# Performance work log

Measured on AMD Instinct MI355X. Metric: run time of the kernel, lower is better.

The kernel has to match this reference:

```python
"""Hybrid autoregressive decoder trunk of DEPTH layers.
Each layer: RMSNorm -> one combined input projection whose columns are split between
  (a) Mamba-2 SSD head group (z gate, x/B/C with depthwise causal conv, dt; chunked SSD scan; gated RMSNorm)
  (b) multi-scale causal pooling head group (4 channel groups, trailing means over 2/4/8/16 positions minus the token,
      per-group linear map, per-channel scale)
-> concatenation over head groups -> one output projection -> residual add;
RMSNorm -> gated MLP with a width-3 causal depthwise conv between up-projection and activation -> residual add;
per-layer input embedding p[i] projected to D_MODEL, times a sigmoid gate from the normalised residual -> residual add.
Final RMSNorm.
Inputs: x (BATCH, SEQ, D_MODEL), p (DEPTH, BATCH, SEQ, D_PLE), per-layer parameters stacked on a leading DEPTH axis.
Output: (BATCH, SEQ, D_MODEL).
"""
import math
import jax, jax.numpy as jnp
from jax import lax

D_MODEL = 1024
BATCH = 2
SEQ = 16384
DEPTH = 4

D_PLE = 256
SSD_WIDTH = 512
SSD_HEAD_DIM = 64
SSD_HEADS = SSD_WIDTH // SSD_HEAD_DIM
SSD_GROUPS = 2
SSD_STATE = 128
SSD_CONV = 4
SSD_CHUNK = 128
SSD_XBC = SSD_WIDTH + 2 * SSD_GROUPS * SSD_STATE
POOL_WINDOWS = (2, 4, 8, 16)
POOL_WIDTH = D_MODEL - SSD_WIDTH
POOL_GROUP = POOL_WIDTH // len(POOL_WINDOWS)
D_MIX = SSD_WIDTH + POOL_WIDTH
D_IN_PROJ = SSD_WIDTH + SSD_XBC + SSD_HEADS + POOL_WIDTH
D_FF = 2816
FFN_CONV = 3
EPS = 1e-6


def rmsnorm(x, g):
    xf = x.astype(jnp.float32)
    y = xf * lax.rsqrt(jnp.mean(xf * xf, axis=-1, keepdims=True) + EPS)
    return (y * g.astype(jnp.float32)).astype(x.dtype)


def causal_dwconv(x, w, b):
    k_taps = w.shape[0]
    s = x.shape[1]
    xp = jnp.pad(x, ((0, 0), (k_taps - 1, 0), (0, 0)))
    out = b + xp[:, 0:s] * w[0]
    for k in range(1, k_taps):
        out = out + xp[:, k:k + s] * w[k]
    return out


def segsum_exp(a):
    q = a.shape[-1]
    cs = jnp.cumsum(a, axis=-1)
    diff = cs[..., :, None] - cs[..., None, :]
    mask = jnp.tril(jnp.ones((q, q), dtype=bool))
    return jnp.exp(jnp.where(mask, diff, -jnp.inf))


def ssd_scan(x, dt, A, B, C):
    b, l, h, p = x.shape
    g, n = B.shape[-2:]
    e = h // g
    q = SSD_CHUNK
    c = l // q
    X = (x * dt[..., None]).reshape(b, c, q, g, e, p)
    a = (dt * A).reshape(b, c, q, g, e).transpose(0, 3, 4, 1, 2)
    Bc = B.reshape(b, c, q, g, n)
    Cc = C.reshape(b, c, q, g, n)
    a_cs = jnp.cumsum(a, axis=-1)
    CB = jnp.einsum('bclgn,bcsgn->bgcls', Cc, Bc)
    M = CB[:, :, None] * segsum_exp(a)
    y_diag = jnp.einsum('bgecls,bcsgep->bclgep', M, X)
    decay_states = jnp.exp(a_cs[..., -1:] - a_cs).transpose(0, 3, 4, 1, 2)
    states = jnp.einsum('bclgn,bclgep->bcgepn', Bc, X * decay_states[..., None])
    chunk_decay = jnp.exp(a_cs[..., -1])

    def step(s, inp):
        dec, st = inp
        return s * dec[..., None, None] + st, s

    init = jnp.zeros((b, g, e, p, n), jnp.float32)
    _, prev = lax.scan(step, init, (jnp.moveaxis(chunk_decay, -1, 0), jnp.moveaxis(states, 1, 0)))
    y_off = jnp.einsum('bclgn,cbgepn->bclgep', Cc, prev) * jnp.exp(a_cs).transpose(0, 3, 4, 1, 2)[..., None]
    return (y_diag + y_off).reshape(b, l, h, p)


def ssd_branch(z, xbc, dt_raw, conv_w, conv_b, dt_bias, a_log, d_skip, norm_g):
    b, s, _ = z.shape
    f32 = jnp.float32
    xbc = jax.nn.silu(causal_dwconv(xbc, conv_w, conv_b))
    xs, Bm, Cm = jnp.split(xbc, [SSD_WIDTH, SSD_WIDTH + SSD_GROUPS * SSD_STATE], axis=-1)
    dt = jax.nn.softplus(dt_raw.astype(f32) + dt_bias.astype(f32))
    A = -jnp.exp(a_log.astype(f32))
    xh = xs.astype(f32).reshape(b, s, SSD_HEADS, SSD_HEAD_DIM)
    y = ssd_scan(xh, dt, A,
                 Bm.astype(f32).reshape(b, s, SSD_GROUPS, SSD_STATE),
                 Cm.astype(f32).reshape(b, s, SSD_GROUPS, SSD_STATE))
    y = y + xh * d_skip.astype(f32)[:, None]
    y = y.reshape(b, s, SSD_WIDTH) * jax.nn.silu(z.astype(f32))
    gs = SSD_WIDTH // SSD_GROUPS
    y = rmsnorm(y.reshape(b, s, SSD_GROUPS, gs), norm_g.reshape(SSD_GROUPS, gs))
    return y.reshape(b, s, SSD_WIDTH).astype(z.dtype)


def pool_branch(u, pool_w, pool_scale):
    b, s, _ = u.shape
    f32 = jnp.float32
    uf = u.astype(f32).reshape(b, s, len(POOL_WINDOWS), POOL_GROUP)
    cs = jnp.cumsum(uf, axis=1)
    pos = jnp.arange(1, s + 1, dtype=f32)
    outs = []
    for gi, w in enumerate(POOL_WINDOWS):
        c = cs[:, :, gi]
        lag = jnp.pad(c, ((0, 0), (w, 0), (0, 0)))[:, :s]
        mean = (c - lag) / jnp.minimum(pos, float(w))[:, None]
        outs.append(mean - uf[:, :, gi])
    pooled = jnp.stack(outs, axis=2)
    mixed = jnp.einsum('bsgc,gcd->bsgd', pooled, pool_w.astype(f32))
    return (mixed.reshape(b, s, POOL_WIDTH) * pool_scale.astype(f32)).astype(u.dtype)


def conv_ffn(h, w_up, conv_w, conv_b, w_down):
    up = causal_dwconv(h @ w_up, conv_w, conv_b)
    gate, val = jnp.split(up, 2, axis=-1)
    return (jax.nn.gelu(gate) * val) @ w_down


def setup_inputs(seed: int = 0) -> dict:
    key = jax.random.key(seed)
    ks = jax.random.split(key, 24)
    f32 = jnp.float32
    L = DEPTH

    def nrm(k, shape, scale):
        return jax.random.normal(k, shape, f32) * scale

    def gain(k, shape):
        return 1.0 + 0.02 * jax.random.normal(k, shape, f32)

    dt0 = jnp.exp(jax.random.uniform(ks[5], (L, SSD_HEADS), f32, math.log(1e-3), math.log(1e-1)))
    return {
        'x': jax.random.normal(ks[0], (BATCH, SEQ, D_MODEL), f32),
        'p': jax.random.normal(ks[1], (DEPTH, BATCH, SEQ, D_PLE), f32),
        'mix_norm_g': gain(ks[2], (L, D_MODEL)),
        'w_in': nrm(ks[3], (L, D_MODEL, D_IN_PROJ), D_MODEL ** -0.5),
        'ssd_conv_w': nrm(ks[4], (L, SSD_CONV, SSD_XBC), SSD_CONV ** -0.5),
        'ssd_conv_b': nrm(ks[6], (L, SSD_XBC), 0.02),
        'ssd_dt_bias': dt0 + jnp.log(-jnp.expm1(-dt0)),
        'ssd_a_log': jnp.log(jax.random.uniform(ks[7], (L, SSD_HEADS), f32, 1.0, 16.0)),
        'ssd_d': gain(ks[8], (L, SSD_HEADS)),
        'ssd_norm_g': gain(ks[9], (L, SSD_WIDTH)),
        'pool_w': nrm(ks[10], (L, len(POOL_WINDOWS), POOL_GROUP, POOL_GROUP), POOL_GROUP ** -0.5),
        'pool_scale': gain(ks[11], (L, POOL_WIDTH)),
        'w_out': nrm(ks[12], (L, D_MIX, D_MODEL), D_MIX ** -0.5),
        'ffn_norm_g': gain(ks[13], (L, D_MODEL)),
        'ffn_w_up': nrm(ks[14], (L, D_MODEL, 2 * D_FF), D_MODEL ** -0.5),
        'ffn_conv_w': nrm(ks[15], (L, FFN_CONV, 2 * D_FF), FFN_CONV ** -0.5),
        'ffn_conv_b': nrm(ks[16], (L, 2 * D_FF), 0.02),
        'ffn_w_down': nrm(ks[17], (L, D_FF, D_MODEL), D_FF ** -0.5),
        'ple_norm_g': gain(ks[18], (L, D_MODEL)),
        'ple_w_gate': nrm(ks[19], (L, D_MODEL, D_MODEL), D_MODEL ** -0.5),
        'ple_w_proj': nrm(ks[20], (L, D_PLE, D_MODEL), D_PLE ** -0.5),
        'final_norm_g': gain(ks[21], (D_MODEL,)),
    }


def reference(x, p, mix_norm_g, w_in, ssd_conv_w, ssd_conv_b, ssd_dt_bias, ssd_a_log, ssd_d, ssd_norm_g,
              pool_w, pool_scale, w_out, ffn_norm_g, ffn_w_up, ffn_conv_w, ffn_conv_b, ffn_w_down,
              ple_norm_g, ple_w_gate, ple_w_proj, final_norm_g):
    h = x
    splits = [SSD_WIDTH, SSD_WIDTH + SSD_XBC, SSD_WIDTH + SSD_XBC + SSD_HEADS]
    for i in range(DEPTH):
        proj = rmsnorm(h, mix_norm_g[i]) @ w_in[i]
        z, xbc, dt_raw, u = jnp.split(proj, splits, axis=-1)
        y_ssd = ssd_branch(z, xbc, dt_raw, ssd_conv_w[i], ssd_conv_b[i], ssd_dt_bias[i],
                           ssd_a_log[i], ssd_d[i], ssd_norm_g[i])
        y_pool = pool_branch(u, pool_w[i], pool_scale[i])
        h = h + jnp.concatenate([y_ssd, y_pool], axis=-1) @ w_out[i]
        h = h + conv_ffn(rmsnorm(h, ffn_norm_g[i]), ffn_w_up[i], ffn_conv_w[i], ffn_conv_b[i], ffn_w_down[i])
        h = h + (p[i] @ ple_w_proj[i]) * jax.nn.sigmoid(rmsnorm(h, ple_norm_g[i]) @ ple_w_gate[i])
    return rmsnorm(h, final_norm_g)
```

## Files before the change

kernel.hip:

```cpp
#include <hip/hip_runtime.h>
#include <hip/hip_cooperative_groups.h>
#include <cstdio>
#include <cstdint>
namespace cg = cooperative_groups;
namespace pg8 {
#define PG8_LAS __attribute__((address_space(3)))
typedef unsigned short bf16_t;
typedef short bf16x8 __attribute__((ext_vector_type(8)));
typedef float f32x4 __attribute__((ext_vector_type(4)));
typedef unsigned u32x4 __attribute__((ext_vector_type(4)));
constexpr int BM = 256, BK = 64, HALF = 128, HTB = HALF * BK * 2  , STAGE_BYTES = 8 * HTB, NXCD = 8, WGM = 8;

__host__ __device__ __forceinline__ int lds_byte(int r, int c) { const int st = (r >> 4) * 2 + (c >> 5), rr = r & 15, cc = c & 31, ob = rr * 64 + cc * 2; return st * 1024 + (ob ^ (((ob >> 9) & 1) << 5)); }
__host__ __device__ __forceinline__ void stage_rc(int b, int& R, int& C) { const int st = b / 1024, sb = b % 1024, swz = sb ^ (((sb >> 9) & 1) << 5); R = (st >> 1) * 16 + swz / 64; C = (st & 1) * 32 + (swz % 64) / 2; }
__host__ __device__ __forceinline__ int perm32(int rho) { const int n = rho >> 4, i = rho & 15; return 8 * (i >> 2) + 4 * n + (i & 3); }

struct Unit { int pm, pn; };
struct Gemm { const bf16_t* A; const bf16_t* Bt; int M, N, K; };

struct StaticOrder {
    int nM, nN, nwg, G, c;
    __host__ __device__ void init(int M, int N, int G_, int c_) { nM = M / BM; nN = N / BM; nwg = nM * nN; G = G_; c = c_; }
    __host__ __device__ bool next(int i, Unit& u) const {
        const long L = (long)i * G + c; if (L >= nwg) return false;
// ... 154 lines not shown
};

__device__ __forceinline__ float bf_lo(unsigned u) { return __uint_as_float(u << 16); }
__device__ __forceinline__ float bf_hi(unsigned u) { return __uint_as_float(u & 0xffff0000u); }
__device__ __forceinline__ float bf2f(bf16_t b) { return __uint_as_float(((unsigned)b) << 16); }
__device__ __forceinline__ bf16_t f2bf(float f) { return (bf16_t)(cvt_pk_bf16(f, 0.f) & 0xffffu); }
__device__ __forceinline__ float fast_sigmoid(float v) { return __builtin_amdgcn_rcpf(1.f + __builtin_amdgcn_exp2f(-1.4426950409f * v)); }
__device__ __forceinline__ float silu_f(float v) { return v * fast_sigmoid(v); }
__device__ __forceinline__ float gelu_tanh(float v) { const float t = v * (1.f + 0.044715f * v * v); return v * __builtin_amdgcn_rcpf(1.f + __builtin_amdgcn_exp2f(-2.302208198f * t)); }
__device__ __forceinline__ float softplus_f(float v) { return v > 20.f ? v : log1pf(__expf(v)); }
__device__ __forceinline__ float wave_sum(float v) {
#pragma unroll
    for (int o = 1; o < 64; o <<= 1) v += __shfl_xor(v, o);
    return v;
}
template <int CTRL> __device__ __forceinline__ float dppf(float v) { return __builtin_bit_cast(float, __builtin_amdgcn_update_dpp(0, __builtin_bit_cast(int, v), CTRL, 0xf, 0xf, true)); }
__device__ __forceinline__ float row_rstd(const float* ss, int row) {
    const f32x4* p = (const f32x4*)(ss + (size_t)row * 16);
    const f32x4 a = p[0], b = p[1], c = p[2], d = p[3];
    const float s = ((a.x + a.y) + (a.z + a.w)) + ((b.x + b.y) + (b.z + b.w)) + ((c.x + c.y) + (c.z + c.w)) + ((d.x + d.y) + (d.z + d.w));
    return rsqrtf(s * (1.f / 1024.f) + EPS);
}
__device__ __forceinline__ float row_rstd_coop(const float* ss, int row, int fq) {
    const f32x4 a = *(const f32x4*)(ss + (size_t)row * 16 + 4 * fq);
    float s = (a.x + a.y) + (a.z + a.w);
    s += __shfl_xor(s, 16); s += __shfl_xor(s, 32);
    return rsqrtf(s * (1.f / 1024.f) + EPS);
}
__device__ __forceinline__ void rstd8(const float* ss, int rbase, int fq, float (&rs)[2][4]) {
    f32x4 a[2][4];
#pragma unroll
    for (int ai = 0; ai < 2; ++ai)
#pragma unroll
        for (int m = 0; m < 4; ++m) a[ai][m] = *(const f32x4*)(ss + (size_t)(rbase + ai * 128 + m * 16) * 16 + 4 * fq);
#pragma unroll
    for (int ai = 0; ai < 2; ++ai)
#pragma unroll
        for (int m = 0; m < 4; ++m) { float s = (a[ai][m].x + a[ai][m].y) + (a[ai][m].z + a[ai][m].w); s += __shfl_xor(s, 16); s += __shfl_xor(s, 32); rs[ai][m] = rsqrtf(s * (1.f / 1024.f) + EPS); }
}
__device__ __forceinline__ void rstd4(const float* ss, int rbase, int fq, float (&rs)[4]) {
    f32x4 a[4];
#pragma unroll
    for (int m = 0; m < 4; ++m) a[m] = *(const f32x4*)(ss + (size_t)(rbase + m * 16) * 16 + 4 * fq);
#pragma unroll
    for (int m = 0; m < 4; ++m) { float s = (a[m].x + a[m].y) + (a[m].z + a[m].w); s += __shfl_xor(s, 16); s += __shfl_xor(s, 32); rs[m] = rsqrtf(s * (1.f / 1024.f) + EPS); }
}
#define LDS_FENCE() asm volatile("s_waitcnt lgkmcnt(0)" ::: "memory")

struct EpiIn {
    static constexpr bool PERM = true, AFTER_DRAIN = false;
    bf16_t* O; const LAS float* rsbuf; mutable int ne;
    __device__ __forceinline__ void operator()(const f32x4 (&acc)[2][2][4][2], const pg8::Unit& u, int wr, int wc, int fr, int fq) const {
        const int col0 = u.pn * 256 + wc * 32 + 8 * fq, rbase = u.pm * 256 + wr * 64 + fr;
        const LAS float* rp = rsbuf + (ne & 1) * 256 + wr * 64 + fr; ++ne;
#pragma unroll
        for (int ai = 0; ai < 2; ++ai)
#pragma unroll
            for (int m = 0; m < 4; ++m) {
                const int row = rbase + ai * 128 + m * 16; const float r1 = rp[ai * 128 + m * 16];
                bf16_t* rowp = O + (size_t)row * NPROJ + col0;
#pragma unroll
                for (int bj = 0; bj < 2; ++bj) { const f32x4 v0 = acc[ai][bj][m][0] * r1, v1 = acc[ai][bj][m][1] * r1;
                    u32x4 w; w.x = cvt_pk_bf16(v0[0], v0[1]); w.y = cvt_pk_bf16(v0[2], v0[3]); w.z = cvt_pk_bf16(v1[0], v1[1]); w.w = cvt_pk_bf16(v1[2], v1[3]);
                    *(u32x4*)(rowp + bj * 128) = w; } }
    }
};
struct EpiQ {
    static constexpr bool PERM = true, AFTER_DRAIN = false;
    bf16_t* O;
    __device__ __forceinline__ void operator()(const f32x4 (&acc)[2][2][4][2], const pg8::Unit& u, int wr, int wc, int fr, int fq) const {
        const int col0 = u.pn * 256 + wc * 32 + 8 * fq;
#pragma unroll
        for (int ai = 0; ai < 2; ++ai)
#pragma unroll
            for (int m = 0; m < 4; ++m) {
                const int row = u.pm * 256 + ai * 128 + wr * 64 + m * 16 + fr; bf16_t* rowp = O + (size_t)row * D + col0;
#pragma unroll
                for (int bj = 0; bj < 2; ++bj) { const f32x4 v0 = acc[ai][bj][m][0], v1 = acc[ai][bj][m][1];
                    u32x4 w; w.x = cvt_pk_bf16(v0[0], v0[1]); w.y = cvt_pk_bf16(v0[2], v0[3]); w.z = cvt_pk_bf16(v1[0], v1[1]); w.w = cvt_pk_bf16(v1[2], v1[3]);
                    *(u32x4*)(rowp + bj * 128) = w; } }
    }
};
template <bool GATE> struct EpiRes {
    static constexpr bool PERM = false, AFTER_DRAIN = false;
    const bf16_t* rin; bf16_t* hb; float* ssw; const float* ssr; const bf16_t* q;
    __device__ __forceinline__ void operator()(const f32x4 (&acc)[2][2][4][2], const pg8::Unit& u, int wr, int wc, int fr, int fq) const {
        constexpr int MB = GATE ? 2 : 4;
        const int col0 = u.pn * 256 + wc * 32 + 4 * fq, rbase = u.pm * 256 + wr * 64 + fr;
        float rs[2][4];
        if (GATE) rstd8(ssr, rbase, fq, rs);
#pragma unroll
        for (int ai = 0; ai < 2; ++ai)
#pragma unroll
            for (int mb = 0; mb < 4; mb += MB) {
                u32x2 hv[MB][4], qv[MB][4];
#pragma unroll
                for (int mm = 0; mm < MB; ++mm)
#pragma unroll
                    for (int c = 0; c < 4; ++c) { const size_t off = (size_t)(rbase + ai * 128 + (mb + mm) * 16) * D + col0 + (c >> 1) * 128 + (c & 1) * 16;
                        hv[mm][c] = *(const u32x2*)(rin + off); if (GATE) qv[mm][c] = *(const u32x2*)(q + off); }
#pragma unroll
                for (int mm = 0; mm < MB; ++mm) { const int m = mb + mm, row = rbase + ai * 128 + m * 16; float sq = 0.f;
#pragma unroll
                    for (int c = 0; c < 4; ++c) { const size_t off = (size_t)row * D + col0 + (c >> 1) * 128 + (c & 1) * 16;
                        const u32x2 hh = hv[mm][c]; f32x4 v = {bf_lo(hh.x), bf_hi(hh.x), bf_lo(hh.y), bf_hi(hh.y)}; const f32x4 a = acc[ai][c >> 1][m][c & 1];
                        if (GATE) { const float r1 = rs[ai][m]; const u32x2 qq = qv[mm][c];
                            v[0] += bf_lo(qq.x) * fast_sigmoid(a[0] * r1); v[1] += bf_hi(qq.x) * fast_sigmoid(a[1] * r1);
                            v[2] += bf_lo(qq.y) * fast_sigmoid(a[2] * r1); v[3] += bf_hi(qq.y) * fast_sigmoid(a[3] * r1); }
                        else v += a;
                        u32x2 w; w.x = cvt_pk_bf16(v[0], v[1]); w.y = cvt_pk_bf16(v[2], v[3]); *(u32x2*)(hb + off) = w;
                        const float r0 = bf_lo(w.x), r1v = bf_hi(w.x), r2 = bf_lo(w.y), r3 = bf_hi(w.y);
                        sq += (r0 * r0 + r1v * r1v) + (r2 * r2 + r3 * r3); }
                    sq += __shfl_xor(sq, 16); sq += __shfl_xor(sq, 32);
                    if (fq == 0) ssw[(size_t)row * 16 + u.pn * 4 + wc] = sq; } }
    }
};
template <bool UP> struct RsOrder : pg8::StaticOrder {
    const float* ss; LAS float* rsbuf; const float* cw; const float* cb; LAS float* pbuf; mutable int na;
    __device__ __forceinline__ void a_ready(const pg8::Unit& u) const {
        int t = threadIdx.x; asm volatile("" : "+v"(t));
        const int par = na & 1; ++na;
        if (UP) { const int qd = t >> 6, c = 2 * (t & 63);
            const float* src = ((qd & 3) == 3 ? cb : cw + (size_t)(qd & 3) * DUP) + (qd >> 2) * DFF + u.pn * 128 + c;
            const f32x2 v = *(const f32x2*)src;
            *(LAS f32x2*)(pbuf + par * 1024 + qd * 128 + c) = v; }
        if (t < 256) { rsbuf[par * 256 + t] = row_rstd(ss, u.pm * 256 + t); }
    }
};
__device__ __forceinline__ f32x2 gelu_tanh2(f32x2 v) {
    const f32x2 t = v * (v * v * 0.044715f + 1.0f), a = t * (-2.302208198f);
    f32x2 e; e.x = __builtin_amdgcn_exp2f(a.x); e.y = __builtin_amdgcn_exp2f(a.y);
    const f32x2 d = e + 1.0f; f32x2 r; r.x = __builtin_amdgcn_rcpf(d.x); r.y = __builtin_amdgcn_rcpf(d.y);
    return v * r;
}
struct EpiUp {
    static constexpr bool PERM = true, AFTER_DRAIN = false;
    bf16_t* act; const LAS float* rsbuf; const LAS float* pbuf; float* head; float* tail; mutable int ne;
    __device__ __forceinline__ void operator()(const f32x4 (&acc)[2][2][4][2], const pg8::Unit& u, int wr, int wc, int fr, int fq) const {
        const LAS float* pp = pbuf + (ne & 1) * 1024 + wc * 32 + 8 * fq; const LAS float* rp = rsbuf + (ne & 1) * 256 + wr * 64 + fr; ++ne;
        const int jg0 = u.pn * 128 + wc * 32 + 8 * fq, rb0 = u.pm * 256 + wr * 64 + fr;
#pragma unroll
        for (int ai = 0; ai < 2; ++ai) {
            const int rbase = rb0 + ai * 128, strip = u.pm * 4 + ai * 2 + wr;
            float rs[4];
#pragma unroll
            for (int m = 0; m < 4; ++m) rs[m] = rp[ai * 128 + m * 16];
            unsigned ow[4][4];
#pragma unroll
            for (int nj = 0; nj < 4; ++nj) {
                const int n = nj >> 1, j0 = 2 * (nj & 1), cl = 4 * n + j0, jg = jg0 + cl;
                const f32x2 w0g = *(const LAS f32x2*)(pp + cl), w1g = *(const LAS f32x2*)(pp + 128 + cl), w2g = *(const LAS f32x2*)(pp + 256 + cl), bg = *(const LAS f32x2*)(pp + 384 + cl);
                const f32x2 w0v = *(const LAS f32x2*)(pp + 512 + cl), w1v = *(const LAS f32x2*)(pp + 640 + cl), w2v = *(const LAS f32x2*)(pp + 768 + cl), bv = *(const LAS f32x2*)(pp + 896 + cl);
                f32x2 pg = {0.f, 0.f}, pv = {0.f, 0.f};
#pragma unroll
                for (int m = 0; m < 4; ++m) {
                    const float r1 = rs[m];
                    const f32x2 ag = {acc[ai][0][m][n][j0], acc[ai][0][m][n][j0 + 1]}, av = {acc[ai][1][m][n][j0], acc[ai][1][m][n][j0 + 1]};
                    const f32x2 xg = ag * r1, xv = av * r1;
                    if (m == 0 && fr < 2) { float* hp = head + ((size_t)(strip * 2 + fr)) * DUP + jg; *(f32x2*)hp = xg; *(f32x2*)(hp + DFF) = xv; }
                    if (m == 3 && fr >= 14) { float* tp = tail + ((size_t)(strip * 2 + fr - 14)) * DUP + jg; *(f32x2*)tp = xg; *(f32x2*)(tp + DFF) = xv; }
                    f32x2 g1, g2, v1, v2;
                    g1.x = dppf<0x111>(xg.x) + dppf<0x10F>(pg.x); g1.y = dppf<0x111>(xg.y) + dppf<0x10F>(pg.y);
                    g2.x = dppf<0x112>(xg.x) + dppf<0x10E>(pg.x); g2.y = dppf<0x112>(xg.y) + dppf<0x10E>(pg.y);
                    v1.x = dppf<0x111>(xv.x) + dppf<0x10F>(pv.x); v1.y = dppf<0x111>(xv.y) + dppf<0x10F>(pv.y);
                    v2.x = dppf<0x112>(xv.x) + dppf<0x10E>(pv.x); v2.y = dppf<0x112>(xv.y) + dppf<0x10E>(pv.y);
                    const f32x2 cgv = w2g * xg + (w1g * g1 + (w0g * g2 + bg));
                    const f32x2 cvv = w2v * xv + (w1v * v1 + (w0v * v2 + bv));
                    const f32x2 o = gelu_tanh2(cgv) * cvv;
                    ow[m][nj] = cvt_pk_bf16(o.x, o.y);
                    pg = xg; pv = xv; } }
#pragma unroll
            for (int m = 0; m < 4; ++m)
                if (!(m == 0 && fr < 2)) { u32x4 w; w.x = ow[m][0]; w.y = ow[m][1]; w.z = ow[m][2]; w.w = ow[m][3]; *(u32x4*)(act + (size_t)(rbase + 16 * m) * DFF + jg0) = w; } }
    }
};
__device__ __forceinline__ void tr_item(const float* W, int ldw, bf16_t* WT, int Kd, int k0, int n0, int sc0, const float* kscale, const float* nscale, LAS float* scr, int lane) {
#pragma unroll
    for (int i = 0; i < 32; ++i) { const int kk = 2 * i + (lane >> 5); float v = W[(size_t)(k0 + kk) * ldw + sc0 + (lane & 31)]; if (kscale) v *= kscale[k0 + kk]; scr[kk * 33 + (lane & 31)] = v; }
    LDS_FENCE();
    const int c = lane & 7;
#pragma unroll
    for (int j = 0; j < 4; ++j) { const int n = (lane >> 3) + 8 * j; const LAS float* s = scr + (8 * c) * 33 + n; const float ns = nscale ? nscale[sc0 + n] : 1.f;
        u32x4 o; o.x = cvt_pk_bf16(s[0] * ns, s[33] * ns); o.y = cvt_pk_bf16(s[2 * 33] * ns, s[3 * 33] * ns); o.z = cvt_pk_bf16(s[4 * 33] * ns, s[5 * 33] * ns); o.w = cvt_pk_bf16(s[6 * 33] * ns, s[7 * 33] * ns);
        *(u32x4*)(WT + (size_t)(n0 + n) * Kd + k0 + 8 * c) = o; }
    LDS_FENCE();
}
__device__ __forceinline__ void phase0(const Params& P, LAS unsigned char* lds, int G, int bid) {
    int tid_ = threadIdx.x; asm volatile("" : "+v"(tid_)); const int tid = tid_, lane = tid & 63, wave = tid >> 6;
    bf16_t* wt = (bf16_t*)(P.ws + OFF_WT);
    LAS float* scr = (LAS float*)(lds + wave * 8704);
    const int gw = bid * 8 + wave, NGW = G * 8;
    constexpr int IPL = 1024 + 512 + 2816 + 1408 + 512 + 128 + 32;
    for (int it = gw; it < NL * IPL; it += NGW) {
        const int l = it / IPL; int r = it % IPL;
        bf16_t* wl = wt + (size_t)l * WLAYER;
// ... 185 lines not shown
#pragma unroll
            for (int e = 0; e < 16; ++e) { const int tl = 32 * mi + (e & 3) + 8 * (e >> 2) + 4 * hq; C.mix[(size_t)(row0 + tl) * D + 512 + gi * 128 + 32 * ni + r] = f2bf(acc[j][e]); } }
    }
    __syncthreads();
}

__device__ __forceinline__ void scan_phase(bf16_t* states, const float* cdecay, int G, int bid) {
    int tid_ = threadIdx.x; asm volatile("" : "+v"(tid_));
    for (int idx = bid * 512 + tid_; idx < 2 * 8 * 64 * 128; idx += G * 512) {
        const int n = idx & 127, p = (idx >> 7) & 63, h = (idx >> 13) & 7, b = idx >> 16;
        bf16_t* sp = states + ((size_t)b * 128 * 8 + h) * 8192 + p * 128 + n; const float* dp = cdecay + (size_t)b * 128 * 8 + h;
        float s = 0.f;
        for (int c0 = 0; c0 < 128; c0 += 16) {
            float v[16], d[16];
#pragma unroll
            for (int i = 0; i < 16; ++i) { v[i] = bf2f(sp[(size_t)(c0 + i) * 8 * 8192]); d[i] = dp[(c0 + i) * 8]; }
#pragma unroll
            for (int i = 0; i < 16; ++i) { sp[(size_t)(c0 + i) * 8 * 8192] = f2bf(s); s = s * d[i] + v[i]; }
        }
    }
}
__device__ __forceinline__ void ssd_s3_job(const SsdCtx& C, LAS unsigned char* lds, int b, int c, int g) {
    int tid_ = threadIdx.x; asm volatile("" : "+v"(tid_)); const int tid = tid_, lane = tid & 63, wave = tid >> 6;
    LAS bf16_t* Cn = (LAS bf16_t*)lds; LAS bf16_t* CBm = (LAS bf16_t*)(lds + 128 * PIT * 2); LAS bf16_t* Bn = (LAS bf16_t*)(lds + 256 * PIT * 2); LAS bf16_t* XT = Bn;
    LAS float* dtT = (LAS float*)(lds + 139264); LAS float* acs = dtT + 512; LAS float* red = dtT + 1024;
    const long row0 = (long)b * SEQ + c * 128;
    { const int tok = tid >> 2, hh = tid & 3; dtT[hh * 128 + tok] = C.dtbuf[(size_t)(row0 + tok) * 8 + 4 * g + hh]; }
    __syncthreads();
    { const float Ah = wave < 4 ? -__expf(C.a_log[4 * g + wave]) : 0.f; (void)chunk_cumsum(dtT, acs, wave, lane, Ah); }
    {
        unsigned v[4][11];
#pragma unroll
        for (int k = 0; k < 4; ++k) { const int idx = tid + 512 * k, cp = idx & 127, r = idx >> 7; const int xch = cp < 64 ? 512 + g * 128 + 2 * cp : 768 + g * 128 + 2 * (cp - 64);
            conv_load(C.proj, row0, 8 * r, c == 0, 512 + xch, v[k]); }
#pragma unroll
        for (int k = 0; k < 4; ++k) { const int idx = tid + 512 * k, cp = idx & 127, r = idx >> 7; const bool isB = cp < 64;
            const int xch = isB ? 512 + g * 128 + 2 * cp : 768 + g * 128 + 2 * (cp - 64);
            float o0[8], o1[8];
            conv_apply(v[k], C.cw, C.cb, xch, o0, o1);
            LAS bf16_t* dst = (isB ? Bn + 2 * cp : Cn + 2 * (cp - 64)) + (8 * r) * PIT;
#pragma unroll
            for (int i = 0; i < 8; ++i) *(LAS unsigned*)(dst + i * PIT) = cvt_pk_bf16(o0[i], o1[i]); }
    }
    unsigned vx[4][11];
#pragma unroll
    for (int k = 0; k < 4; ++k) { const int idx = tid + 512 * k, cp = idx & 127, r = idx >> 7; conv_load(C.proj, row0, 8 * r, c == 0, 512 + g * 256 + 2 * cp, vx[k]); }
    __syncthreads();
    {
        const int mi = wave >> 1, r = lane & 31, hq = lane >> 5;
        f32x16 acc[2];
#pragma unroll
        for (int j = 0; j < 2; ++j)
#pragma unroll
            for (int e = 0; e < 16; ++e) acc[j][e] = 0.f;
#pragma unroll 2
        for (int ks = 0; ks < 8; ++ks) {
            const bf16x8 a = *(const LAS bf16x8*)(Cn + (32 * mi + r) * PIT + 16 * ks + 8 * hq);
#pragma unroll
            for (int j = 0; j < 2; ++j) { const int ni = 2 * (wave & 1) + j; const bf16x8 bb = *(const LAS bf16x8*)(Bn + (32 * ni + r) * PIT + 16 * ks + 8 * hq); acc[j] = MFMA32(a, bb, acc[j]); }
        }
#pragma unroll
        for (int j = 0; j < 2; ++j) { const int ni = 2 * (wave & 1) + j;
#pragma unroll
            for (int e = 0; e < 16; ++e) { const int l = 32 * mi + (e & 3) + 8 * (e >> 2) + 4 * hq; CBm[l * PIT + 32 * ni + r] = f2bf(acc[j][e]); } }
    }
    __syncthreads();
#pragma unroll
    for (int k = 0; k < 4; ++k) { const int idx = tid + 512 * k, cp = idx & 127, r = idx >> 7; const int xch = g * 256 + 2 * cp;
        float o0[8], o1[8];
        conv_apply(vx[k], C.cw, C.cb, xch, o0, o1);
        LAS bf16_t* dst = XT + (2 * cp) * PIT + 8 * r;
        u32x4 w0, w1; w0.x = cvt_pk_bf16(o0[0], o0[1]); w0.y = cvt_pk_bf16(o0[2], o0[3]); w0.z = cvt_pk_bf16(o0[4], o0[5]); w0.w = cvt_pk_bf16(o0[6], o0[7]);
        w1.x = cvt_pk_bf16(o1[0], o1[1]); w1.y = cvt_pk_bf16(o1[2], o1[3]); w1.z = cvt_pk_bf16(o1[4], o1[5]); w1.w = cvt_pk_bf16(o1[6], o1[7]);
        *(LAS u32x4*)dst = w0; *(LAS u32x4*)(dst + PIT) = w1; }
    __syncthreads();
    const int hh = wave >> 1, lh = wave & 1, r = lane & 31, hq = lane >> 5, h = 4 * g + hh;
    f32x16 acc[2][2];
#pragma unroll
    for (int i = 0; i < 2; ++i)
#pragma unroll
        for (int j = 0; j < 2; ++j)
#pragma unroll
            for (int e = 0; e < 16; ++e) acc[i][j][e] = 0.f;
    {
        const bf16_t* pv = C.states + ((size_t)(b * 128 + c) * 8 + h) * 64 * 128;
        bf16x8 pa[8][2];
#pragma unroll
        for (int ks = 0; ks < 8; ++ks)
#pragma unroll
            for (int i = 0; i < 2; ++i) pa[ks][i] = *(const bf16x8*)(pv + (32 * i + r) * 128 + 16 * ks + 8 * hq);
#pragma unroll
        for (int ks = 0; ks < 8; ++ks) {
            bf16x8 bb[2];
#pragma unroll
            for (int i = 0; i < 2; ++i) bb[i] = *(const LAS bf16x8*)(Cn + (64 * lh + 32 * i + r) * PIT + 16 * ks + 8 * hq);
#pragma unroll
            for (int i = 0; i < 2; ++i)
#pragma unroll
                for (int j = 0; j < 2; ++j) acc[i][j] = MFMA32(pa[ks][i], bb[j], acc[i][j]);
        }
#pragma unroll
        for (int j = 0; j < 2; ++j) { const float el = __expf(acs[hh * 128 + 64 * lh + 32 * j + r]);
#pragma unroll
            for (int i = 0; i < 2; ++i)
#pragma unroll
                for (int e = 0; e < 16; ++e) acc[i][j][e] *= el; }
    }
#pragma unroll
    for (int li = 0; li < 2; ++li) {
        const int l = 64 * lh + 32 * li + r; const float al = acs[hh * 128 + l];
        const int nks = 4 * lh + 2 * li + 2;
        for (int ks = 0; ks < nks; ++ks) {
            const int s0 = 16 * ks + 8 * hq;
            const u32x4 cb = *(const LAS u32x4*)(CBm + l * PIT + s0);
            const f32x4 as0 = *(const LAS f32x4*)(acs + hh * 128 + s0), as1 = *(const LAS f32x4*)(acs + hh * 128 + s0 + 4);
            const f32x4 d0 = *(const LAS f32x4*)(dtT + hh * 128 + s0), d1 = *(const LAS f32x4*)(dtT + hh * 128 + s0 + 4);
            float m[8];
            m[0] = bf_lo(cb.x) * __expf(al - as0[0]) * d0[0]; m[1] = bf_hi(cb.x) * __expf(al - as0[1]) * d0[1];
            m[2] = bf_lo(cb.y) * __expf(al - as0[2]) * d0[2]; m[3] = bf_hi(cb.y) * __expf(al - as0[3]) * d0[3];
            m[4] = bf_lo(cb.z) * __expf(al - as1[0]) * d1[0]; m[5] = bf_hi(cb.z) * __expf(al - as1[1]) * d1[1];
            m[6] = bf_lo(cb.w) * __expf(al - as1[2]) * d1[2]; m[7] = bf_hi(cb.w) * __expf(al - as1[3]) * d1[3];
#pragma unroll
            for (int j = 0; j < 8; ++j) m[j] = (s0 + j <= l) ? m[j] : 0.f;
            u32x4 mw; mw.x = cvt_pk_bf16(m[0], m[1]); mw.y = cvt_pk_bf16(m[2], m[3]); mw.z = cvt_pk_bf16(m[4], m[5]); mw.w = cvt_pk_bf16(m[6], m[7]);
            const bf16x8 mf = __builtin_bit_cast(bf16x8, mw);
#pragma unroll
            for (int pi = 0; pi < 2; ++pi) { const bf16x8 a = *(const LAS bf16x8*)(XT + (64 * hh + 32 * pi + r) * PIT + s0); acc[pi][li] = MFMA32(a, mf, acc[pi][li]); }
        }
    }
    const float Dh = C.d_skip[h];
    float sq[2] = {0.f, 0.f};
#pragma unroll
    for (int li = 0; li < 2; ++li) { const int l = 64 * lh + 32 * li + r;
#pragma unroll
        for (int pi = 0; pi < 2; ++pi)
#pragma unroll
            for (int e4 = 0; e4 < 4; ++e4) { const int p0 = 32 * pi + 8 * e4 + 4 * hq;
                const u32x2 zz = *(const u32x2*)(C.proj + (size_t)(row0 + l) * NPROJ + g * 256 + hh * 64 + p0);
                const float zf[4] = {bf_lo(zz.x), bf_hi(zz.x), bf_lo(zz.y), bf_hi(zz.y)};
#pragma unroll
                for (int k = 0; k < 4; ++k) { const float xs = bf2f(XT[(64 * hh + p0 + k) * PIT + l]); float y = acc[pi][li][4 * e4 + k] + xs * Dh; y *= silu_f(zf[k]); acc[pi][li][4 * e4 + k] = y; sq[li] += y * y; } }
        sq[li] += __shfl_xor(sq[li], 32);
        if (hq == 0) red[hh * 128 + l] = sq[li]; }
    __syncthreads();
#pragma unroll
    for (int li = 0; li < 2; ++li) { const int l = 64 * lh + 32 * li + r;
        const float rstd = rsqrtf((red[l] + red[128 + l] + red[256 + l] + red[384 + l]) * (1.f / 256.f) + EPS);
#pragma unroll
        for (int pi = 0; pi < 2; ++pi)
#pragma unroll
            for (int e4 = 0; e4 < 4; ++e4) { const int p0 = 32 * pi + 8 * e4 + 4 * hq, ch = g * 256 + hh * 64 + p0;
                const f32x4 ng = *(const f32x4*)(C.norm_g + ch);
                u32x2 w; w.x = cvt_pk_bf16(acc[pi][li][4 * e4] * rstd * ng[0], acc[pi][li][4 * e4 + 1] * rstd * ng[1]); w.y = cvt_pk_bf16(acc[pi][li][4 * e4 + 2] * rstd * ng[2], acc[pi][li][4 * e4 + 3] * rstd * ng[3]);
                *(u32x2*)(C.mix + (size_t)(row0 + l) * D + ch) = w; } }
    __syncthreads();
}

struct FixIn { f32x2 tm2[2], tm1[2], h0[2], h1[2], w0[2], w1[2], w2[2], bb[2]; };
__device__ __forceinline__ void fix_load(const float* head, const float* tail, const float* cw, const float* cb, int s, int j, FixIn& f) {
    const bool first = (s & 255) == 0;
#pragma unroll
    for (int gv = 0; gv < 2; ++gv) { const int col = j + gv * DFF; const f32x2 z = {0.f, 0.f};
        f.tm2[gv] = first ? z : *(const f32x2*)(tail + (size_t)((s - 1) * 2) * DUP + col); f.tm1[gv] = first ? z : *(const f32x2*)(tail + (size_t)((s - 1) * 2 + 1) * DUP + col);
        f.h0[gv] = *(const f32x2*)(head + (size_t)(s * 2) * DUP + col); f.h1[gv] = *(const f32x2*)(head + (size_t)(s * 2 + 1) * DUP + col);
        f.w0[gv] = *(const f32x2*)(cw + col); f.w1[gv] = *(const f32x2*)(cw + DUP + col); f.w2[gv] = *(const f32x2*)(cw + 2 * DUP + col); f.bb[gv] = *(const f32x2*)(cb + col); }
}
__device__ __forceinline__ void fix_apply(const FixIn& f, bf16_t* act, int s, int j) {
    f32x2 c0[2], c1[2];
#pragma unroll
    for (int gv = 0; gv < 2; ++gv) { c0[gv] = f.bb[gv] + f.w0[gv] * f.tm2[gv] + f.w1[gv] * f.tm1[gv] + f.w2[gv] * f.h0[gv]; c1[gv] = f.bb[gv] + f.w0[gv] * f.tm1[gv] + f.w1[gv] * f.h0[gv] + f.w2[gv] * f.h1[gv]; }
    *(unsigned*)(act + (size_t)(64 * s) * DFF + j) = cvt_pk_bf16(gelu_tanh(c0[0].x) * c0[1].x, gelu_tanh(c0[0].y) * c0[1].y);
    *(unsigned*)(act + (size_t)(64 * s + 1) * DFF + j) = cvt_pk_bf16(gelu_tanh(c1[0].x) * c1[1].x, gelu_tanh(c1[0].y) * c1[1].y);
}
__device__ __forceinline__ void fixup_phase(const Params& P, int l, bf16_t* act, const float* head, const float* tail, int G, int bid) {
    const float* cw = P.fconv_w + (size_t)l * 3 * DUP; const float* cb = P.fconv_b + (size_t)l * DUP;
    int tid_ = threadIdx.x; asm volatile("" : "+v"(tid_)); const int gt = bid * 512 + tid_, NT = G * 512;
    constexpr int NI = 512 * (DFF / 2);
    for (int idx = gt; idx < NI; idx += 2 * NT) {
        const int i2 = idx + NT; const bool two = i2 < NI;
        FixIn f0, f1;
        fix_load(head, tail, cw, cb, idx / (DFF / 2), 2 * (idx % (DFF / 2)), f0);
        if (two) fix_load(head, tail, cw, cb, i2 / (DFF / 2), 2 * (i2 % (DFF / 2)), f1);
        fix_apply(f0, act, idx / (DFF / 2), 2 * (idx % (DFF / 2)));
        if (two) fix_apply(f1, act, i2 / (DFF / 2), 2 * (i2 % (DFF / 2)));
    }
}

#define XB_TMO      128
#define XB_XCNT(j)  (256  + 64 * (j))
#define XB_XSUB(j)  (1280 + 64 * (j))
#define XB_XGEN(j)  (2304 + 64 * (j))
#define XB_TOP      3328
#define XB_TOPGEN   3392
#define XCD_BAR_WORDS 3456
#define XB_SPIN_CAP (1u << 18)

__device__ __forceinline__ unsigned xb_ld(unsigned* p)              { return __hip_atomic_load(p, __ATOMIC_RELAXED, __HIP_MEMORY_SCOPE_AGENT); }
__device__ __forceinline__ unsigned xb_add(unsigned* p, unsigned v) { return __hip_atomic_fetch_add(p, v, __ATOMIC_RELAXED, __HIP_MEMORY_SCOPE_AGENT); }
__device__ __forceinline__ unsigned xb_xcc_id() { return (unsigned)__builtin_amdgcn_s_getreg((3 << 11) | 20) & 0xFu; }
#define XB_SPIN(cond, bar) do { unsigned _sp = 0; while (cond) { __builtin_amdgcn_s_sleep(1); \
    if ((++_sp & 255u) == 0u) { if (xb_ld(&(bar)[XB_TMO])) break; if (_sp > XB_SPIN_CAP) { atomicAdd(&(bar)[XB_TMO], 1u); break; } } } } while (0)

struct XcdBarrier {
    unsigned* bar; unsigned x;
    volatile LAS unsigned* st;
};

__device__ __forceinline__ XcdBarrier xcd_barrier_post(unsigned* bar, volatile LAS unsigned* st) {
    XcdBarrier b; b.bar = bar; b.x = xb_xcc_id(); b.st = st;
    if (threadIdx.x == 0) (void)xb_add(&bar[XB_XCNT(b.x)], 1u);
    return b;
}
__device__ __forceinline__ void xcd_barrier_complete(unsigned* bar, unsigned x, unsigned& nloc, unsigned& nx) {
    const unsigned G = gridDim.x * gridDim.y * gridDim.z;
    unsigned sum, cnt, mine, sp = 0u;
    for (;;) {
        sum = 0u; cnt = 0u; mine = 0u;
#pragma unroll
        for (unsigned j = 0; j < 16; ++j) { const unsigned c = xb_ld(&bar[XB_XCNT(j)]); sum += c; cnt += (c > 0u) ? 1u : 0u; mine = (j == x) ? c : mine; }
        if (sum == G) break;
        __builtin_amdgcn_s_sleep(1);
        if ((++sp & 255u) == 0u) { if (xb_ld(&bar[XB_TMO])) break; if (sp > XB_SPIN_CAP) { atomicAdd(&bar[XB_TMO], 1u); break; } }
    }
    nloc = mine > 0u ? mine : 1u; nx = cnt > 0u ? cnt : 1u;
}

__device__ __forceinline__ void xcd_barrier(const XcdBarrier& b) {
    asm volatile("s_waitcnt vmcnt(0)" ::: "memory");
    __syncthreads();
    if (threadIdx.x == 0) {
        unsigned* bar = b.bar;
        __builtin_amdgcn_s_waitcnt(0);
        unsigned nloc = b.st[0], nx = b.st[1];
        if (nloc == 0u) { xcd_barrier_complete(bar, b.x, nloc, nx); b.st[0] = nloc; b.st[1] = nx; }
        const unsigned old = xb_add(&bar[XB_XSUB(b.x)], 1u);
        const unsigned gen = old / nloc;
        if (old + 1u == (gen + 1u) * nloc) {
// ... 106 lines not shown
```

Measured before the change: 4.969 ms.

## Widen residual epilogue stores and stage SSD z-gate and output through LDS

The residual GEMM epilogue now uses the permuted accumulator layout, so each lane loads and stores 16-byte vectors instead of 8-byte pieces. In the SSD chunk kernel, the z-gate tile is prefetched into registers with coalesced 16-byte loads before the MFMA work and then staged in LDS. The gated-normalised output is also written to LDS first and copied out to global memory in coalesced rows. Both changes target scattered narrow global accesses, at the cost of extra barriers, LDS reuse and extra registers held across the MFMA loop.

```diff
diff --git a/kernel.hip b/kernel.hip
--- a/kernel.hip
+++ b/kernel.hip
@@ -260,35 +260,41 @@
     }
 };
 template <bool GATE> struct EpiRes {
-    static constexpr bool PERM = false, AFTER_DRAIN = false;
+    static constexpr bool PERM = true, AFTER_DRAIN = false;
     const bf16_t* rin; bf16_t* hb; float* ssw; const float* ssr; const bf16_t* q;
     __device__ __forceinline__ void operator()(const f32x4 (&acc)[2][2][4][2], const pg8::Unit& u, int wr, int wc, int fr, int fq) const {
         constexpr int MB = GATE ? 2 : 4;
-        const int col0 = u.pn * 256 + wc * 32 + 4 * fq, rbase = u.pm * 256 + wr * 64 + fr;
+        const int col0 = u.pn * 256 + wc * 32 + 8 * fq, rbase = u.pm * 256 + wr * 64 + fr;
         float rs[2][4];
         if (GATE) rstd8(ssr, rbase, fq, rs);
 #pragma unroll
         for (int ai = 0; ai < 2; ++ai)
 #pragma unroll
             for (int mb = 0; mb < 4; mb += MB) {
-                u32x2 hv[MB][4], qv[MB][4];
+                u32x4 hv[MB][2], qv[MB][2];
 #pragma unroll
                 for (int mm = 0; mm < MB; ++mm)
 #pragma unroll
-                    for (int c = 0; c < 4; ++c) { const size_t off = (size_t)(rbase + ai * 128 + (mb + mm) * 16) * D + col0 + (c >> 1) * 128 + (c & 1) * 16;
-                        hv[mm][c] = *(const u32x2*)(rin + off); if (GATE) qv[mm][c] = *(const u32x2*)(q + off); }
+                    for (int bj = 0; bj < 2; ++bj) { const size_t off = (size_t)(rbase + ai * 128 + (mb + mm) * 16) * D + col0 + bj * 128;
+                        hv[mm][bj] = *(const u32x4*)(rin + off); if (GATE) qv[mm][bj] = *(const u32x4*)(q + off); }
 #pragma unroll
                 for (int mm = 0; mm < MB; ++mm) { const int m = mb + mm, row = rbase + ai * 128 + m * 16; float sq = 0.f;
 #pragma unroll
-                    for (int c = 0; c < 4; ++c) { const size_t off = (size_t)row * D + col0 + (c >> 1) * 128 + (c & 1) * 16;
-                        const u32x2 hh = hv[mm][c]; f32x4 v = {bf_lo(hh.x), bf_hi(hh.x), bf_lo(hh.y), bf_hi(hh.y)}; const f32x4 a = acc[ai][c >> 1][m][c & 1];
-                        if (GATE) { const float r1 = rs[ai][m]; const u32x2 qq = qv[mm][c];
-                            v[0] += bf_lo(qq.x) * fast_sigmoid(a[0] * r1); v[1] += bf_hi(qq.x) * fast_sigmoid(a[1] * r1);
-                            v[2] += bf_lo(qq.y) * fast_sigmoid(a[2] * r1); v[3] += bf_hi(qq.y) * fast_sigmoid(a[3] * r1); }
-                        else v += a;
-                        u32x2 w; w.x = cvt_pk_bf16(v[0], v[1]); w.y = cvt_pk_bf16(v[2], v[3]); *(u32x2*)(hb + off) = w;
-                        const float r0 = bf_lo(w.x), r1v = bf_hi(w.x), r2 = bf_lo(w.y), r3 = bf_hi(w.y);
-                        sq += (r0 * r0 + r1v * r1v) + (r2 * r2 + r3 * r3); }
+                    for (int bj = 0; bj < 2; ++bj) { const size_t off = (size_t)row * D + col0 + bj * 128;
+                        const u32x4 hh = hv[mm][bj]; const f32x4 a0 = acc[ai][bj][m][0], a1 = acc[ai][bj][m][1];
+                        float v[8] = {bf_lo(hh.x), bf_hi(hh.x), bf_lo(hh.y), bf_hi(hh.y), bf_lo(hh.z), bf_hi(hh.z), bf_lo(hh.w), bf_hi(hh.w)};
+                        const float a[8] = {a0[0], a0[1], a0[2], a0[3], a1[0], a1[1], a1[2], a1[3]};
+                        if (GATE) { const float r1 = rs[ai][m]; const u32x4 qq = qv[mm][bj];
+                            const float qf[8] = {bf_lo(qq.x), bf_hi(qq.x), bf_lo(qq.y), bf_hi(qq.y), bf_lo(qq.z), bf_hi(qq.z), bf_lo(qq.w), bf_hi(qq.w)};
+#pragma unroll
+                            for (int k = 0; k < 8; ++k) v[k] += qf[k] * fast_sigmoid(a[k] * r1); }
+                        else {
+#pragma unroll
+                            for (int k = 0; k < 8; ++k) v[k] += a[k]; }
+                        u32x4 w; w.x = cvt_pk_bf16(v[0], v[1]); w.y = cvt_pk_bf16(v[2], v[3]); w.z = cvt_pk_bf16(v[4], v[5]); w.w = cvt_pk_bf16(v[6], v[7]);
+                        *(u32x4*)(hb + off) = w;
+                        const float r0 = bf_lo(w.x), r1v = bf_hi(w.x), r2 = bf_lo(w.y), r3 = bf_hi(w.y), r4 = bf_lo(w.z), r5 = bf_hi(w.z), r6 = bf_lo(w.w), r7 = bf_hi(w.w);
+                        sq += ((r0 * r0 + r1v * r1v) + (r2 * r2 + r3 * r3)) + ((r4 * r4 + r5 * r5) + (r6 * r6 + r7 * r7)); }
                     sq += __shfl_xor(sq, 16); sq += __shfl_xor(sq, 32);
                     if (fq == 0) ssw[(size_t)row * 16 + u.pn * 4 + wc] = sq; } }
     }
@@ -640,6 +646,11 @@
         for (int j = 0; j < 2; ++j)
 #pragma unroll
             for (int e = 0; e < 16; ++e) acc[i][j][e] = 0.f;
+    constexpr int ZP = 264;
+    LAS bf16_t* zbuf = (LAS bf16_t*)lds;
+    u32x4 zr[8];
+#pragma unroll
+    for (int k = 0; k < 8; ++k) { const int pc = tid + 512 * k, zrow = pc >> 5, c16 = pc & 31; zr[k] = *(const u32x4*)(C.proj + (size_t)(row0 + zrow) * NPROJ + g * 256 + c16 * 8); }
     {
         const bf16_t* pv = C.states + ((size_t)(b * 128 + c) * 8 + h) * 64 * 128;
         bf16x8 pa[8][2];
@@ -686,6 +697,10 @@
             for (int pi = 0; pi < 2; ++pi) { const bf16x8 a = *(const LAS bf16x8*)(XT + (64 * hh + 32 * pi + r) * PIT + s0); acc[pi][li] = MFMA32(a, mf, acc[pi][li]); }
         }
     }
+    __syncthreads();
+#pragma unroll
+    for (int k = 0; k < 8; ++k) { const int pc = tid + 512 * k, zrow = pc >> 5, c16 = pc & 31; *(LAS u32x4*)(zbuf + zrow * ZP + c16 * 8) = zr[k]; }
+    __syncthreads();
     const float Dh = C.d_skip[h];
     float sq[2] = {0.f, 0.f};
 #pragma unroll
@@ -694,7 +709,7 @@
         for (int pi = 0; pi < 2; ++pi)
 #pragma unroll
             for (int e4 = 0; e4 < 4; ++e4) { const int p0 = 32 * pi + 8 * e4 + 4 * hq;
-                const u32x2 zz = *(const u32x2*)(C.proj + (size_t)(row0 + l) * NPROJ + g * 256 + hh * 64 + p0);
+                const u32x2 zz = *(const LAS u32x2*)(zbuf + l * ZP + hh * 64 + p0);
                 const float zf[4] = {bf_lo(zz.x), bf_hi(zz.x), bf_lo(zz.y), bf_hi(zz.y)};
 #pragma unroll
                 for (int k = 0; k < 4; ++k) { const float xs = bf2f(XT[(64 * hh + p0 + k) * PIT + l]); float y = acc[pi][li][4 * e4 + k] + xs * Dh; y *= silu_f(zf[k]); acc[pi][li][4 * e4 + k] = y; sq[li] += y * y; } }
@@ -710,7 +725,10 @@
             for (int e4 = 0; e4 < 4; ++e4) { const int p0 = 32 * pi + 8 * e4 + 4 * hq, ch = g * 256 + hh * 64 + p0;
                 const f32x4 ng = *(const f32x4*)(C.norm_g + ch);
                 u32x2 w; w.x = cvt_pk_bf16(acc[pi][li][4 * e4] * rstd * ng[0], acc[pi][li][4 * e4 + 1] * rstd * ng[1]); w.y = cvt_pk_bf16(acc[pi][li][4 * e4 + 2] * rstd * ng[2], acc[pi][li][4 * e4 + 3] * rstd * ng[3]);
-                *(u32x2*)(C.mix + (size_t)(row0 + l) * D + ch) = w; } }
+                *(LAS u32x2*)(zbuf + l * ZP + hh * 64 + p0) = w; } }
+    __syncthreads();
+#pragma unroll
+    for (int k = 0; k < 8; ++k) { const int pc = tid + 512 * k, zrow = pc >> 5, c16 = pc & 31; *(u32x4*)(C.mix + (size_t)(row0 + zrow) * D + g * 256 + c16 * 8) = *(const LAS u32x4*)(zbuf + zrow * ZP + c16 * 8); }
     __syncthreads();
 }
 
```

Result: faster. 4.780 ms (-3.8%).
